# Performance work log

Hardware: AMD Instinct MI355X
Metric: run time of the kernel (lower is better)

The kernel has to match this reference:

```python
"""Hybrid diffusion / flow-matching backbone: 4 interleaved layers over latent tokens with a context prefix.

Layer i uses token mixer (i mod 2): 0 = differential attention with 2-D axial rotary positions,
1 = short gated convolution (LFM2 style). Every layer is followed by a gated ConvFFN.
All sub-layers are pre-RMSNorm and adaLN-modulated (shift, scale, gate from SiLU(cond) through a
per-layer linear map), with plain residual adds. There is one final RMSNorm.
Context tokens pass through the same layer weights, are modulated by c_ctx, and read only
context tokens. Latent queries attend in one softmax to all latent keys plus all context keys.

Inputs : x (BATCH, SEQ, D_MODEL), c (BATCH, D_MODEL), ctx (BATCH, CTX_LEN, D_MODEL), c_ctx (D_MODEL,)
         plus stacked per-layer weights (see setup_inputs).
Output : (BATCH, SEQ, D_MODEL) latent stream after the final RMSNorm.
"""
import math
import jax, jax.numpy as jnp
from jax import lax

D_MODEL = 2048
BATCH = 2
SEQ = 8192
DEPTH = 4

GRID_W = 64
CTX_LEN = 256
N_MIXERS = 2
N_ATTN = (DEPTH + N_MIXERS - 1) // N_MIXERS
N_CONV = DEPTH // N_MIXERS
DIFF_HEADS = 8
HEAD_DIM = 128
V_HEAD_DIM = 2 * HEAD_DIM
QK_WIDTH = DIFF_HEADS * 2 * HEAD_DIM
V_WIDTH = DIFF_HEADS * V_HEAD_DIM
QKV_WIDTH = 2 * QK_WIDTH + V_WIDTH
ROPE_THETA = 10000.0
Q_BLOCK = 128
CONV_W = 3
D_FF = 5632
N_MOD = 6
EPS = 1e-6


def rmsnorm(x, gain=None):
    xf = x.astype(jnp.float32)
    y = (xf * lax.rsqrt(jnp.mean(xf * xf, axis=-1, keepdims=True) + EPS)).astype(x.dtype)
    return y if gain is None else y * gain


def adaln(cond, w_ada, b_ada):
    mod = jax.nn.silu(cond) @ w_ada + b_ada
    return jnp.split(mod, N_MOD, axis=-1)


def modulate(h, shift, scale):
    return h * (1.0 + scale) + shift


def dwconv3(x, w):
    xp = jnp.pad(x, ((0, 0), (1, 1), (0, 0)))
    return xp[:, :-2] * w[0] + xp[:, 1:-1] * w[1] + xp[:, 2:] * w[2]


def axial_rope_tables(n_tokens):
    rows = n_tokens // GRID_W
    row = jnp.repeat(jnp.arange(rows, dtype=jnp.float32), GRID_W)
    col = jnp.tile(jnp.arange(GRID_W, dtype=jnp.float32), rows)
    half = HEAD_DIM // 2
    inv_freq = 1.0 / (ROPE_THETA ** (jnp.arange(0, half, 2, dtype=jnp.float32) / half))
    ang_r = row[:, None] * inv_freq
    ang_c = col[:, None] * inv_freq
    return (jnp.cos(ang_r), jnp.sin(ang_r), jnp.cos(ang_c), jnp.sin(ang_c))


def _rot_half(x, cos, sin):
    x1, x2 = jnp.split(x, 2, axis=-1)
    return jnp.concatenate([x1 * cos - x2 * sin, x2 * cos + x1 * sin], axis=-1)


def apply_axial_rope(x, tables):
    cr, sr, cc, sc = [t[None, :, None, None, :].astype(x.dtype) for t in tables]
    xr, xcol = jnp.split(x, 2, axis=-1)
    return jnp.concatenate([_rot_half(xr, cr, sr), _rot_half(xcol, cc, sc)], axis=-1)


def diff_attn_core(q, k, v, lam):
    s = jnp.einsum('bqhid,bkhid->bhiqk', q, k) * (HEAD_DIM ** -0.5)
    p = jax.nn.softmax(s.astype(jnp.float32), axis=-1)
    a = p[:, :, 0] - lam * p[:, :, 1]
    return jnp.einsum('bhqk,bkhe->bqhe', a.astype(v.dtype), v)


def latent_diff_attn(q, k_all, v_all, lam):
    b, t = q.shape[0], q.shape[1]
    nb = t // Q_BLOCK
    qb = q.reshape(b, nb, Q_BLOCK, DIFF_HEADS, 2, HEAD_DIM).transpose(1, 0, 2, 3, 4, 5)
    out = lax.map(lambda qblk: diff_attn_core(qblk, k_all, v_all, lam), qb)
    return out.transpose(1, 0, 2, 3, 4).reshape(b, t, DIFF_HEADS, V_HEAD_DIM)


def diff_head_out(o, subln_gain, lam_init, w_o):
    o = rmsnorm(o, subln_gain) * (1.0 - lam_init)
    return o.reshape(o.shape[0], o.shape[1], V_WIDTH) @ w_o


def split_qk(y, t):
    b = y.shape[0]
    return y.reshape(b, t, DIFF_HEADS, 2, HEAD_DIM)


def diff_attn_mixer(hl, hc, w_qkv, w_o, lq1, lk1, lq2, lk2, subln_gain, lam_init, rope_tables, need_ctx_out):
    b, t = hl.shape[0], hl.shape[1]
    lc = hc.shape[1]
    lam = (jnp.exp(jnp.sum(lq1.astype(jnp.float32) * lk1.astype(jnp.float32)))
           - jnp.exp(jnp.sum(lq2.astype(jnp.float32) * lk2.astype(jnp.float32))) + lam_init)
    yl = hl @ w_qkv
    ql = apply_axial_rope(split_qk(yl[..., :QK_WIDTH], t), rope_tables)
    kl = apply_axial_rope(split_qk(yl[..., QK_WIDTH:2 * QK_WIDTH], t), rope_tables)
    vl = yl[..., 2 * QK_WIDTH:].reshape(b, t, DIFF_HEADS, V_HEAD_DIM)
    if need_ctx_out:
        yc = hc @ w_qkv
        qc = split_qk(yc[..., :QK_WIDTH], lc)
        kv_c = yc[..., QK_WIDTH:]
    else:
        kv_c = hc @ w_qkv[:, QK_WIDTH:]
    kc = split_qk(kv_c[..., :QK_WIDTH], lc)
    vc = kv_c[..., QK_WIDTH:].reshape(b, lc, DIFF_HEADS, V_HEAD_DIM)
    k_all = jnp.concatenate([kl, kc], axis=1)
    v_all = jnp.concatenate([vl, vc], axis=1)
    out_l = diff_head_out(latent_diff_attn(ql, k_all, v_all, lam), subln_gain, lam_init, w_o)
    out_c = None
    if need_ctx_out:
        out_c = diff_head_out(diff_attn_core(qc, kc, vc, lam), subln_gain, lam_init, w_o)
    return out_l, out_c


def short_conv_mixer(h, w_in, conv_w, w_out):
    y = h @ w_in
    gb, gc, xv = jnp.split(y, 3, axis=-1)
    return (gb * dwconv3(gc * xv, conv_w)) @ w_out


def conv_ffn(h, w_up, conv_w, w_down):
    u = dwconv3(h @ w_up, conv_w)
    g, v = jnp.split(u, 2, axis=-1)
    return (jax.nn.silu(g) * v) @ w_down


def setup_inputs(seed: int = 0) -> dict:
    key = jax.random.key(seed)
    ks = jax.random.split(key, 24)
    f32 = jnp.float32
    nrm = lambda k, shape, s: jax.random.normal(k, shape, f32) * s
    d = D_MODEL
    return {
        "x": nrm(ks[0], (BATCH, SEQ, d), 1.0),
        "c": nrm(ks[1], (BATCH, d), 1.0),
        "ctx": nrm(ks[2], (BATCH, CTX_LEN, d), 1.0),
        "c_ctx": nrm(ks[3], (d,), 1.0),
        "w_ada": nrm(ks[4], (DEPTH, d, N_MOD * d), 0.5 * d ** -0.5),
        "b_ada": nrm(ks[5], (DEPTH, N_MOD * d), 0.02),
        "attn_w_qkv": nrm(ks[6], (N_ATTN, d, QKV_WIDTH), d ** -0.5),
        "attn_w_o": nrm(ks[7], (N_ATTN, V_WIDTH, d), V_WIDTH ** -0.5),
        "attn_lambda_q1": nrm(ks[8], (N_ATTN, HEAD_DIM), 0.1),
        "attn_lambda_k1": nrm(ks[9], (N_ATTN, HEAD_DIM), 0.1),
        "attn_lambda_q2": nrm(ks[10], (N_ATTN, HEAD_DIM), 0.1),
        "attn_lambda_k2": nrm(ks[11], (N_ATTN, HEAD_DIM), 0.1),
        "attn_subln_gain": 1.0 + nrm(ks[12], (N_ATTN, V_HEAD_DIM), 0.02),
        "sconv_w_in": nrm(ks[13], (N_CONV, d, 3 * d), d ** -0.5),
        "sconv_conv": nrm(ks[14], (N_CONV, CONV_W, d), CONV_W ** -0.5),
        "sconv_w_out": nrm(ks[15], (N_CONV, d, d), d ** -0.5),
        "ffn_w_up": nrm(ks[16], (DEPTH, d, 2 * D_FF), d ** -0.5),
        "ffn_conv": nrm(ks[17], (DEPTH, CONV_W, 2 * D_FF), CONV_W ** -0.5),
        "ffn_w_down": nrm(ks[18], (DEPTH, D_FF, d), D_FF ** -0.5),
        "final_gain": 1.0 + nrm(ks[19], (d,), 0.02),
    }


def reference(x, c, ctx, c_ctx, w_ada, b_ada, attn_w_qkv, attn_w_o, attn_lambda_q1, attn_lambda_k1,
              attn_lambda_q2, attn_lambda_k2, attn_subln_gain, sconv_w_in, sconv_conv, sconv_w_out,
              ffn_w_up, ffn_conv, ffn_w_down, final_gain):
    n_tokens = x.shape[1]
    rope_tables = axial_rope_tables(n_tokens)
    last_attn = max(i for i in range(DEPTH) if i % N_MIXERS == 0)
    xl, xc = x, ctx
    for i in range(DEPTH):
        ctx_update = i < last_attn
        ctx_read = i <= last_attn and i % N_MIXERS == 0
        sh1, sc1, g1, sh2, sc2, g2 = [m[:, None, :] for m in adaln(c, w_ada[i], b_ada[i])]
        hl = modulate(rmsnorm(xl), sh1, sc1)
        if ctx_update or ctx_read:
            csh1, csc1, cg1, csh2, csc2, cg2 = adaln(c_ctx, w_ada[i], b_ada[i])
            hc = modulate(rmsnorm(xc), csh1, csc1)
        if i % N_MIXERS == 0:
            a = i // N_MIXERS
            lam_init = 0.8 - 0.6 * math.exp(-0.3 * i)
            yl, yc = diff_attn_mixer(hl, hc, attn_w_qkv[a], attn_w_o[a], attn_lambda_q1[a], attn_lambda_k1[a],
                                     attn_lambda_q2[a], attn_lambda_k2[a], attn_subln_gain[a], lam_init,
                                     rope_tables, ctx_update)
        else:
            j = i // N_MIXERS
            yl = short_conv_mixer(hl, sconv_w_in[j], sconv_conv[j], sconv_w_out[j])
            if ctx_update:
                yc = short_conv_mixer(hc, sconv_w_in[j], sconv_conv[j], sconv_w_out[j])
        xl = xl + g1 * yl
        xl = xl + g2 * conv_ffn(modulate(rmsnorm(xl), sh2, sc2), ffn_w_up[i], ffn_conv[i], ffn_w_down[i])
        if ctx_update:
            xc = xc + cg1 * yc
            xc = xc + cg2 * conv_ffn(modulate(rmsnorm(xc), csh2, csc2), ffn_w_up[i], ffn_conv[i], ffn_w_down[i])
    return rmsnorm(xl, final_gain)
```

## Files before the change

### kernel.hip

```cpp
#include <hip/hip_runtime.h>
#include <hip/hip_bf16.h>
#include <cstdio>
#include <cstdint>

#ifndef MK_PER_PHASE
#define MK_PER_PHASE 0
#endif

constexpr int DM = 2048, NBATCH = 2, SEQ = 8192, CTXL = 256, DEPTH = 4;
constexpr int ROWS_B = SEQ + CTXL;
constexpr int R = NBATCH * ROWS_B;
constexpr int PAN_B = ROWS_B / 256;
constexpr int NPAN = R / 256;
constexpr int QKVW = 6144, DFF = 5632, UPW = 2 * DFF, NMODW = 6 * DM;
constexpr float EPS = 1e-6f;
constexpr int NWAVES = 8;

__constant__ float INV_FREQ[32] = {1.f, 0.749894202f, 0.562341332f, 0.421696514f, 0.316227764f, 0.237137392f, 0.177827939f, 0.133352146f, 0.100000001f, 0.0749894157f, 0.0562341288f,
    0.0421696492f, 0.0316227786f, 0.0237137359f, 0.0177827943f, 0.0133352149f, 0.00999999978f, 0.00749894232f, 0.00562341325f, 0.00421696482f, 0.00316227786f, 0.00237137382f, 0.00177827943f,
    0.00133352145f, 0.00100000005f, 0.000749894185f, 0.000562341302f, 0.000421696546f, 0.000316227786f, 0.000237137385f, 0.00017782794f, 0.00013335215f};

__device__ __forceinline__ int opaque_tid(int wid_s) { int t = wid_s * 64 + (int)__builtin_amdgcn_mbcnt_hi(~0u, __builtin_amdgcn_mbcnt_lo(~0u, 0u)); asm volatile("" : "+v"(t)); return t; }

template <int X> __device__ __forceinline__ float swz_xor(float v) { return __builtin_bit_cast(float, __builtin_amdgcn_ds_swizzle(__builtin_bit_cast(int, v), (X << 10) | 0x1f)); }
__device__ __forceinline__ float half_sum32(float v) { v += swz_xor<1>(v); v += swz_xor<2>(v); v += swz_xor<4>(v); v += swz_xor<8>(v); v += swz_xor<16>(v); return v; }

namespace pg8 {
#define PG8_LAS __attribute__((address_space(3)))
typedef unsigned short bf16_t;
typedef short bf16x8 __attribute__((ext_vector_type(8)));
typedef float f32x4 __attribute__((ext_vector_type(4)));
typedef float f32x2 __attribute__((ext_vector_type(2)));
typedef unsigned u32x4 __attribute__((ext_vector_type(4)));
constexpr int BM = 256, BK = 64, HALF = 128, HTB = HALF * BK * 2  , STAGE_BYTES = 8 * HTB, NXCD = 8;

__host__ __device__ __forceinline__ int lds_byte(int r, int c) { const int st = (r >> 4) * 2 + (c >> 5), rr = r & 15, cc = c & 31, ob = rr * 64 + cc * 2; return st * 1024 + (ob ^ (((ob >> 9) & 1) << 5)); }
__host__ __device__ __forceinline__ void stage_rc(int b, int& R_, int& C_) { const int st = b / 1024, sb = b % 1024, swz = sb ^ (((sb >> 9) & 1) << 5); R_ = (st >> 1) * 16 + swz / 64; C_ = (st & 1) * 32 + (swz % 64) / 2; }
__host__ __device__ __forceinline__ int perm32(int rho) { const int n = rho >> 4, i = rho & 15; return 8 * (i >> 2) + 4 * n + (i & 3); }

struct Unit { int pm, pn, k0, nt, kpart, swap; };
struct Gemm { const bf16_t* A; const bf16_t* Bt; int K; };

struct PanelOrder {
    int nM, nN, nwg, G, c, ktiles, cfg;
    __device__ __forceinline__ void init(int nM_, int nN_, int G_, int c_, int skip_, int ktiles_, int ksplit_ = 0, int wgm_ = 4, int vswap_ = 0) { nM = nM_; nN = nN_; nwg = nM * nN; G = G_; c = c_; ktiles = ktiles_; cfg = skip_ | (ksplit_ << 4) | (wgm_ << 8) | (vswap_ << 16); }
    __device__ __forceinline__ bool next(int i, Unit& u) const {
        const int skip = cfg & 15, ksplit = (cfg >> 4) & 15, WGM = (cfg >> 8) & 255, vswap = cfg >> 16;
        const long L = (long)i * G + c;
        if (L >= nwg) { const int sidx = (int)(L - nwg); if (sidx >= 2 * nN * ksplit) return false;
            const int ts = sidx / ksplit, kp = sidx % ksplit, per = ktiles / ksplit;
            u.pm = (ts < nN) ? 32 : 65; u.pn = (ts < nN) ? ts : ts - nN; u.k0 = kp * per; u.nt = per; u.kpart = kp; u.swap = (vswap && u.pn >= vswap) ? 1 : 0; return true; }
        int wgid = (int)L; { const int q = nwg / NXCD, r = nwg % NXCD, xcd = wgid % NXCD, off = wgid / NXCD; wgid = (xcd < r ? xcd * (q + 1) : r * (q + 1) + (xcd - r) * q) + off; }
        const int nig = WGM * nN, gid = wgid / nig, fm = gid * WGM, gsz = (nM - fm) < WGM ? (nM - fm) : WGM;
        int pm = fm + ((wgid % nig) % gsz); u.pn = (wgid % nig) / gsz;
        if (skip) pm += (pm >= 32) ? 1 : 0;
        u.pm = pm; u.k0 = 0; u.nt = ktiles; u.kpart = -1; u.swap = (vswap && u.pn >= vswap) ? 1 : 0; return true;
    }
    __device__ __forceinline__ void a_ready(const Unit&) const {}
    __device__ __forceinline__ void done(const Unit&) const {}
};

__device__ __forceinline__ unsigned cvt_pk_bf16(float lo, float hi) { unsigned r; asm volatile("v_cvt_pk_bf16_f32 %0, %1, %2" : "=v"(r) : "v"(lo), "v"(hi)); return r; }

struct EpiStoreBf16 {
    static constexpr bool PERM = true, AFTER_DRAIN = false, SIMPLE_STORE = true;
    bf16_t* O; int ldc;
    __device__ __forceinline__ void operator()(const f32x4 (&acc)[2][2][4][2], const Unit& u, int wr, int wc, int fr, int fq) const {
        const int row0 = u.pm * BM + wr * 64 + fr; const int col0 = u.pn * BM + wc * 32 + 8 * fq;
#pragma unroll
        for (int ai = 0; ai < 2; ++ai)
#pragma unroll
            for (int m = 0; m < 4; ++m) { bf16_t* rowp = O + (size_t)(row0 + ai * HALF + m * 16) * ldc + col0;
#pragma unroll
                for (int bj = 0; bj < 2; ++bj) { const f32x4 v0 = acc[ai][bj][m][0], v1 = acc[ai][bj][m][1];
                    u32x4 w; w.x = cvt_pk_bf16(v0[0], v0[1]); w.y = cvt_pk_bf16(v0[2], v0[3]); w.z = cvt_pk_bf16(v1[0], v1[1]); w.w = cvt_pk_bf16(v1[2], v1[3]);
                    *(u32x4*)(rowp + bj * HALF) = w; } }
    }
};
__device__ __forceinline__ unsigned pk4_fp8(float a, float b, float c, float d) {
    int w = __builtin_amdgcn_cvt_pk_fp8_f32(a, b, 0, false); w = __builtin_amdgcn_cvt_pk_fp8_f32(c, d, w, true); return (unsigned)w; }
typedef unsigned u32x2 __attribute__((ext_vector_type(2)));
struct EpiQKV {
    static constexpr bool PERM = true, AFTER_DRAIN = false, SIMPLE_STORE = true;
    unsigned char* Q8; const float* rope; unsigned char* KT; unsigned char* VT; int wid0;
    __device__ __forceinline__ void operator()(const f32x4 (&acc)[2][2][4][2], const Unit& u, int wr_, int wc_, int fr_, int fq_) const {
        const int tid_ = opaque_tid(wid0), wid_ = __builtin_amdgcn_readfirstlane(tid_ >> 6), lane_ = tid_ & 63, wr = wid_ >> 2, wc = wid_ & 3, fr = lane_ & 15, fq = lane_ >> 4;
        (void)wr_; (void)wc_; (void)fr_; (void)fq_;
        const int pp = u.pm % PAN_B, bb = u.pm / PAN_B;
        if (u.swap) {
            const int hh_ = u.pn - 16;
#pragma unroll
            for (int ai = 0; ai < 2; ++ai)
#pragma unroll
                for (int m = 0; m < 4; ++m) { const int vc = ai * HALF + wr * 64 + m * 16 + fr, cb = vc >> 5, nn = vc & 31;
#pragma unroll
                    for (int bj = 0; bj < 2; ++bj) { const int jt = pp * 4 + 2 * bj + (wc >> 1), f = wc & 1;
                        unsigned char* img = VT + ((size_t)((bb * 8 + hh_) * 132 + jt) * 16384 + (size_t)(cb * 2048 + f * 1024 + 4 * fq));
                        const f32x4 v0 = acc[ai][bj][m][0], v1 = acc[ai][bj][m][1];
                        *(unsigned*)(img + nn * 16) = pk4_fp8(v0[0], v0[1], v0[2], v0[3]);
                        *(unsigned*)(img + (nn + 32) * 16) = pk4_fp8(v1[0], v1[1], v1[2], v1[3]); } }
            return; }
        const bool do_rope = (pp != 32);
        const int t0 = pp * 256 + wr * 64 + fr; const int f0 = 16 * (wc & 1) + 4 * fq;
        const int cl = wc * 32 + 8 * fq;
#pragma unroll
        for (int ai = 0; ai < 2; ++ai)
#pragma unroll
            for (int m = 0; m < 4; ++m) { const int rowu = u.pm * BM + ai * HALF + wr * 64 + m * 16 + fr;
                const int jt = pp * 4 + 2 * ai + wr, kr = 16 * m + fr;
                f32x4 cs0 = (f32x4){1.f, 0.f, 1.f, 0.f}, cs1 = cs0;
                if (do_rope) { const int t = t0 + ai * HALF + m * 16; const int pos = (wc < 2) ? (t >> 6) : (t & 63);
                    const f32x4* cp = (const f32x4*)(rope + (size_t)(pos * 32 + f0) * 2); cs0 = cp[0]; cs1 = cp[1]; }
#pragma unroll
                for (int bj = 0; bj < 2; ++bj) { const f32x4 v0 = acc[ai][bj][m][0], v1 = acc[ai][bj][m][1];
                    const float a0 = v0[0] * cs0[0] - v0[1] * cs0[1], a1 = v0[1] * cs0[0] + v0[0] * cs0[1];
                    const float a2 = v0[2] * cs0[2] - v0[3] * cs0[3], a3 = v0[3] * cs0[2] + v0[2] * cs0[3];
                    const float b0 = v1[0] * cs1[0] - v1[1] * cs1[1], b1 = v1[1] * cs1[0] + v1[0] * cs1[1];
                    const float b2 = v1[2] * cs1[2] - v1[3] * cs1[3], b3 = v1[3] * cs1[2] + v1[2] * cs1[3];
                    constexpr float SQC = 0.3570958286295132f;
                    u32x2 w; w.x = pk4_fp8(a0 * SQC, a1 * SQC, a2 * SQC, a3 * SQC); w.y = pk4_fp8(b0 * SQC, b1 * SQC, b2 * SQC, b3 * SQC);
                    unsigned char* dst;
                    if (u.pn < 8) dst = Q8 + (size_t)rowu * DM + u.pn * BM + bj * HALF + cl;
                    else { const int hs = (u.pn - 8) * 2 + bj;
                        dst = KT + ((size_t)((bb * 16 + hs) * 132 + jt) * 8192 + (size_t)((((kr >> 5) * 2 + (cl >> 6)) * 2 + ((cl >> 4) & 1)) * 1024 + ((kr & 31) + 32 * ((cl >> 5) & 1)) * 16 + (cl & 15))); }
                    *(u32x2*)dst = w; } }
    }
};
struct EpiResidual {
    static constexpr bool PERM = false, AFTER_DRAIN = false, SIMPLE_STORE = false;
    float* X; const float* gate3; int gstride; const float* xin; const float* cin; float* slab; const float* zeros;
    __device__ __forceinline__ void operator()(const f32x4 (&acc)[2][2][4][2], const Unit& u, int wr, int wc, int fr, int fq) const {
        const int pp = u.pm % PAN_B, bb = u.pm / PAN_B; const int set = (pp == 32) ? 2 : bb;
        const float* g = gate3 + (size_t)set * gstride;
        const int col0 = u.pn * BM + wc * 32 + 4 * fq;
        f32x4 gv[2][2];
#pragma unroll
        for (int bj = 0; bj < 2; ++bj)
#pragma unroll
            for (int n = 0; n < 2; ++n) gv[bj][n] = *(const f32x4*)(g + col0 + bj * HALF + n * 16);
        const bool part = u.kpart >= 0;
        float* dstb = part ? slab + ((size_t)u.kpart * 512 + (size_t)bb * 256) * DM : X + (size_t)u.pm * BM * DM;
        const float* srcb = part ? zeros : (xin ? ((pp == 32) ? cin + (size_t)bb * CTXL * DM : xin + (size_t)(bb * SEQ + pp * 256) * DM) : X + (size_t)u.pm * BM * DM);
        const size_t sstr = part ? 0 : DM;
#pragma unroll
        for (int ai = 0; ai < 2; ++ai)
#pragma unroll
            for (int m = 0; m < 4; ++m) { const int rr = ai * HALF + wr * 64 + m * 16 + fr; float* rowp = dstb + (size_t)rr * DM + col0; const float* rowb = srcb + (size_t)rr * sstr + col0;
#pragma unroll
                for (int bj = 0; bj < 2; ++bj)
#pragma unroll
                    for (int n = 0; n < 2; ++n) { const f32x4 x = *(const f32x4*)(rowb + bj * HALF + n * 16); *(f32x4*)(rowp + bj * HALF + n * 16) = x + gv[bj][n] * acc[ai][bj][m][n]; }
                if (m & 1) asm volatile("" ::: "memory"); }
// ... 150 lines not shown
    const int aoff = lds_byte(wr * 64 + fr, fq * 8), boff = lds_byte(wc * 32 + fr, fq * 8);
#define PG8_SA(b, h) (((b) * 2 + (h)) * HTB)
#define PG8_SB(b, h) ((4 + (b) * 2 + (h)) * HTB)
#define PG8_STAGE(bufoff, gbase, voff) do { _Pragma("unroll") for (int _i = 0; _i < 2; ++_i) \
        __builtin_amdgcn_global_load_lds((const unsigned*)(((const char*)(gbase) + _i * rstep64) + (voff)), (PG8_LAS unsigned*)(lds + (bufoff) + ldsw + _i * 8192), 16, 0, 0); } while (0)
#define PG8_LDA(dst, b, h) do { if constexpr (FP8) { _Pragma("unroll") for (int m = 0; m < 4; ++m) { dst##8[m].lo = *(const PG8_LAS v4i_*)(lds + PG8_SA(b, h) + aoff + m * 2048); dst##8[m].hi = *(const PG8_LAS v4i_*)(lds + PG8_SA(b, h) + aoff + m * 2048 + 1024); } } \
        else { _Pragma("unroll") for (int m = 0; m < 4; ++m) _Pragma("unroll") for (int k = 0; k < 2; ++k) dst[m][k] = *(const PG8_LAS bf16x8*)(lds + PG8_SA(b, h) + aoff + m * 2048 + k * 1024); } } while (0)
#define PG8_LDB(dst, b, h) do { if constexpr (FP8) { _Pragma("unroll") for (int n = 0; n < 2; ++n) { dst##8[n].lo = *(const PG8_LAS v4i_*)(lds + PG8_SB(b, h) + boff + n * 2048); dst##8[n].hi = *(const PG8_LAS v4i_*)(lds + PG8_SB(b, h) + boff + n * 2048 + 1024); } } \
        else { _Pragma("unroll") for (int n = 0; n < 2; ++n) _Pragma("unroll") for (int k = 0; k < 2; ++k) dst[n][k] = *(const PG8_LAS bf16x8*)(lds + PG8_SB(b, h) + boff + n * 2048 + k * 1024); } } while (0)
#define PG8_MMA(ai, bj, At, Bt) do { __builtin_amdgcn_s_setprio(1); \
        if constexpr (FP8) { _Pragma("unroll") for (int m = 0; m < 4; ++m) _Pragma("unroll") for (int n = 0; n < 2; ++n) \
                acc[ai][bj][m][n] = __builtin_amdgcn_mfma_scale_f32_16x16x128_f8f6f4(Bt##8[n], At##8[m], acc[ai][bj][m][n], 0, 0, 0, 0, 0, 0); } \
        else { _Pragma("unroll") for (int m = 0; m < 4; ++m) _Pragma("unroll") for (int n = 0; n < 2; ++n) _Pragma("unroll") for (int k = 0; k < 2; ++k) \
            acc[ai][bj][m][n] = __builtin_amdgcn_mfma_f32_16x16x32_bf16(Bt[n][k], At[m][k], acc[ai][bj][m][n], 0, 0, 0); } \
        __builtin_amdgcn_s_setprio(0); } while (0)
#define PG8_WAIT_V(n) asm volatile("s_waitcnt vmcnt(" #n ")" ::: "memory")
#define PG8_WAIT_L(n) asm volatile("s_waitcnt lgkmcnt(" #n ")" ::: "memory")
#define PG8_BAR __builtin_amdgcn_s_barrier()
#define PG8_SCHED __builtin_amdgcn_sched_barrier(0)
    Unit cur, nxt; int ui = 0;
    if (!S.next(0, cur)) return;
    f32x4 acc[2][2][4][2];
#pragma unroll
    for (int a = 0; a < 2; ++a)
#pragma unroll
        for (int b = 0; b < 2; ++b)
#pragma unroll
            for (int m = 0; m < 4; ++m)
#pragma unroll
                for (int n = 0; n < 2; ++n) acc[a][b][m][n] = (f32x4){0.f, 0.f, 0.f, 0.f};
    bf16x8 At[4][2], B0[2][2], B1[2][2];
    typedef int v8i_ __attribute__((ext_vector_type(8))); typedef int v4i_ __attribute__((ext_vector_type(4)));
    v8i_ At8[4], B08[2], B18[2];
    const char* cA = (cur.swap ? (const char*)g.Bt + (size_t)cur.pn * tstep : (const char*)g.A + (size_t)cur.pm * tstep) + (size_t)cur.k0 * kstep;
    const char* cB = (cur.swap ? (const char*)g.A + (size_t)cur.pm * tstep : (const char*)g.Bt + (size_t)cur.pn * tstep) + (size_t)cur.k0 * kstep;
    nt = cur.nt;
    S.a_ready(cur);
    if constexpr (SP2) {
        PG8_STAGE(PG8_SB(0, 0), cB, voffB); PG8_STAGE(PG8_SB(0, 1), cB + hstep, voffB); PG8_STAGE(PG8_SA(0, 0), cA, voffA); PG8_STAGE(PG8_SA(0, 1), cA + hstep, voffA);
        if (wr == 1) PG8_BAR;
        PG8_WAIT_V(2); PG8_BAR;
        PG8_STAGE(PG8_SB(1, 0), cB + kstep, voffB); PG8_STAGE(PG8_SA(1, 0), cA + kstep, voffA); PG8_STAGE(PG8_SB(1, 1), cB + hstep + kstep, voffB);
        PG8_WAIT_V(6); PG8_BAR;
    } else {
        PG8_STAGE(PG8_SB(0, 0), cB, voffB); PG8_STAGE(PG8_SA(0, 0), cA, voffA); PG8_STAGE(PG8_SB(0, 1), cB + hstep, voffB); PG8_STAGE(PG8_SA(0, 1), cA + hstep, voffA);
        if (wr == 1) PG8_BAR;
        PG8_WAIT_V(4); PG8_BAR;
        PG8_STAGE(PG8_SB(1, 0), cB + kstep, voffB); PG8_STAGE(PG8_SA(1, 0), cA + kstep, voffA); PG8_STAGE(PG8_SB(1, 1), cB + hstep + kstep, voffB);
        PG8_WAIT_V(6); PG8_BAR;
    }
    for (;;) {
        const bool has_next = S.next(ui + 1, nxt);
        const char* nA = has_next ? (nxt.swap ? (const char*)g.Bt + (size_t)nxt.pn * tstep : (const char*)g.A + (size_t)nxt.pm * tstep) + (size_t)nxt.k0 * kstep : cA;
        const char* nB = has_next ? (nxt.swap ? (const char*)g.A + (size_t)nxt.pm * tstep : (const char*)g.Bt + (size_t)nxt.pn * tstep) + (size_t)nxt.k0 * kstep : cB;
        for (int t = 0; t < nt; t += 2) {
            const bool last = (t == nt - 2);
            const char* a1 = cA + (size_t)(t + 1) * kstep;
            const char* a2 = last ? nA : cA + (size_t)(t + 2) * kstep; const char* b2 = last ? nB : cB + (size_t)(t + 2) * kstep;
            const char* a3 = a2 + kstep; const char* b3 = b2 + kstep;
            if (last && has_next) S.a_ready(nxt);
            if constexpr (SP2) {
            PG8_LDB(B0, 0, 0); PG8_LDB(B1, 0, 1); PG8_SCHED; PG8_LDA(At, 0, 0); PG8_STAGE(PG8_SA(1, 1), a1 + hstep, voffA);
            PG8_WAIT_V(8); PG8_WAIT_L(0); PG8_BAR; PG8_MMA(0, 0, At, B0); PG8_MMA(0, 1, At, B1); PG8_BAR; PG8_SCHED;
            PG8_LDA(At, 0, 1); PG8_STAGE(PG8_SB(0, 0), b2, voffB); PG8_STAGE(PG8_SB(0, 1), b2 + hstep, voffB); PG8_STAGE(PG8_SA(0, 0), a2, voffA);
            PG8_WAIT_V(8); PG8_WAIT_L(0); PG8_BAR; PG8_MMA(1, 0, At, B0); PG8_MMA(1, 1, At, B1); PG8_BAR; PG8_SCHED;
            PG8_LDB(B0, 1, 0); PG8_LDB(B1, 1, 1); PG8_SCHED; PG8_LDA(At, 1, 0); PG8_STAGE(PG8_SA(0, 1), a2 + hstep, voffA);
            PG8_WAIT_V(8); PG8_WAIT_L(0); PG8_BAR; PG8_MMA(0, 0, At, B0); PG8_MMA(0, 1, At, B1); PG8_BAR; PG8_SCHED;
            PG8_LDA(At, 1, 1); PG8_STAGE(PG8_SB(1, 0), b3, voffB); PG8_STAGE(PG8_SB(1, 1), b3 + hstep, voffB); PG8_STAGE(PG8_SA(1, 0), a3, voffA);
            PG8_WAIT_V(8); PG8_WAIT_L(0); PG8_BAR; PG8_MMA(1, 0, At, B0); PG8_MMA(1, 1, At, B1); PG8_BAR; PG8_SCHED;
            } else {
            PG8_LDB(B0, 0, 0); PG8_SCHED; PG8_LDA(At, 0, 0); PG8_STAGE(PG8_SA(1, 1), a1 + hstep, voffA);
            PG8_WAIT_L(8); PG8_BAR; PG8_WAIT_L(0); PG8_MMA(0, 0, At, B0); PG8_BAR; PG8_SCHED;
            PG8_LDB(B1, 0, 1); PG8_STAGE(PG8_SB(0, 0), b2, voffB);
            PG8_BAR; PG8_WAIT_L(0); PG8_MMA(0, 1, At, B1); PG8_BAR;
            PG8_LDA(At, 0, 1); PG8_STAGE(PG8_SA(0, 0), a2, voffA);
            PG8_BAR; PG8_WAIT_L(0); PG8_MMA(1, 0, At, B0); PG8_BAR; PG8_SCHED;
            PG8_STAGE(PG8_SB(0, 1), b2 + hstep, voffB);
            PG8_WAIT_V(6); PG8_BAR; PG8_MMA(1, 1, At, B1); PG8_BAR;
            PG8_LDB(B0, 1, 0); PG8_SCHED; PG8_LDA(At, 1, 0); PG8_STAGE(PG8_SA(0, 1), a2 + hstep, voffA);
            PG8_WAIT_L(8); PG8_BAR; PG8_WAIT_L(0); PG8_MMA(0, 0, At, B0); PG8_BAR; PG8_SCHED;
            PG8_LDB(B1, 1, 1); PG8_STAGE(PG8_SB(1, 0), b3, voffB);
            PG8_BAR; PG8_WAIT_L(0); PG8_MMA(0, 1, At, B1); PG8_BAR;
            PG8_LDA(At, 1, 1); PG8_STAGE(PG8_SA(1, 0), a3, voffA);
            PG8_BAR; PG8_WAIT_L(0); PG8_MMA(1, 0, At, B0); PG8_BAR; PG8_SCHED;
            PG8_STAGE(PG8_SB(1, 1), b3 + hstep, voffB);
            PG8_WAIT_V(6); PG8_BAR; PG8_MMA(1, 1, At, B1); PG8_BAR;
            }
        }
        if constexpr (ALIGN_EPI) { if (wr == 0) PG8_BAR; }
        if constexpr (!Epi::AFTER_DRAIN) { E(acc, cur, wr, wc, fr, fq);
            S.done(cur); }
        if (!has_next) break;
#pragma unroll
        for (int a = 0; a < 2; ++a)
#pragma unroll
            for (int b = 0; b < 2; ++b)
#pragma unroll
                for (int m = 0; m < 4; ++m)
#pragma unroll
                    for (int n = 0; n < 2; ++n) acc[a][b][m][n] = (f32x4){0.f, 0.f, 0.f, 0.f};
        cur = nxt; cA = nA; cB = nB; ++ui; nt = cur.nt;
        if constexpr (ALIGN_EPI) { if (wr == 1) PG8_BAR; }
    }
    PG8_WAIT_V(0);
    if constexpr (!ALIGN_EPI) { if (wr == 0) PG8_BAR; }
    PG8_BAR;
#undef PG8_SA
#undef PG8_SB
#undef PG8_STAGE
#undef PG8_LDA
#undef PG8_LDB
#undef PG8_MMA
#undef PG8_WAIT_V
#undef PG8_WAIT_L
#undef PG8_BAR
#undef PG8_SCHED
}
}

namespace att {
using bf16 = __hip_bfloat16;
constexpr int D = 128, NW = 8, QBLK = 32, KVBLK = 64;
constexpr float SCALE = 0.088388347648318440f;
constexpr float THR = 8.f;
constexpr int LDQ = QKVW, LDK = QKVW, LDO = 2048;
// ... 375 lines not shown
#define F_WUP ((bf16r*)(F.ws + WS_WUP))
#define F_WDN ((bf16r*)(F.ws + WS_WDN))
#define F_H ((bf16r*)(F.ws + WS_H))
#define F_QKV ((bf16r*)(F.ws + WS_QKV))
#define F_Y ((bf16r*)(F.ws + WS_Y))
#define F_ACT ((bf16r*)(F.ws + WS_ACT))
#define F_YE ((float*)(F.ws + WS_YE))
#define F_SLAB ((float*)(F.ws + WS_SLAB))
#define F_PE ((float*)(F.ws + WS_PE))
#define F_GB ((bf16r*)(F.ws + WS_QKV))
#define F_CZ ((bf16r*)(F.ws + WS_QKV + 66 * MiB))

__device__ __forceinline__ unsigned pk4f8(float a, float b, float c, float d) { int w = __builtin_amdgcn_cvt_pk_fp8_f32(a, b, 0, false); w = __builtin_amdgcn_cvt_pk_fp8_f32(c, d, w, true); return (unsigned)w; }
__device__ __forceinline__ void p0_transpose_item(const float* W, int K, int N, bf16r* WT, int permk, LAS float* scr, int item, int lane, bool fp8out = false) {
    const int nblk = N / 64, kb = item / nblk, nb = item % nblk, k0 = 64 * kb, n0 = 64 * nb;
    const float* src = W + (size_t)(k0 + (lane >> 4)) * N + n0 + 4 * (lane & 15);
    LAS float* sdst = scr + (lane >> 4) * 65 + 4 * (lane & 15);
#pragma unroll
    for (int h = 0; h < 2; ++h) { f32x4 v[8];
#pragma unroll
        for (int i = 0; i < 8; ++i) v[i] = *(const GAS f32x4*)(src + (size_t)(4 * (8 * h + i)) * N);
#pragma unroll
        for (int i = 0; i < 8; ++i) { LAS float* d = sdst + 4 * (8 * h + i) * 65; d[0] = v[i].x; d[1] = v[i].y; d[2] = v[i].z; d[3] = v[i].w; } }
    asm volatile("s_waitcnt lgkmcnt(0)" ::: "memory");
    const int c = lane & 7;
    const bool il = (permk == 1) && (n0 < 4096);
    int db = n0;
    if (permk == 2) { const bool isv = n0 >= DFF; const int c0 = isv ? n0 - DFF : n0; db = (c0 >> 7) * 256 + (c0 & 127) + (isv ? 128 : 0); }
    if (permk == 3) { if (n0 < DM) db = 2 * DM + n0; else { const bool isx = n0 >= 2 * DM; const int c0 = n0 - (isx ? 2 * DM : DM); db = (c0 >> 7) * 256 + (c0 & 127) + (isx ? 128 : 0); } }
#pragma unroll
    for (int j = 0; j < 8; ++j) { const int n = (lane >> 3) + 8 * j; const LAS float* s = scr + (8 * c) * 65 + n;
        v4u o; o.x = pk2(s[0 * 65], s[1 * 65]); o.y = pk2(s[2 * 65], s[3 * 65]); o.z = pk2(s[4 * 65], s[5 * 65]); o.w = pk2(s[6 * 65], s[7 * 65]);
        const int nd = il ? (2 * (n & 31) + (n >> 5)) : n;
        if (fp8out) { v2u o8; o8.x = pk4f8(s[0 * 65], s[1 * 65], s[2 * 65], s[3 * 65]); o8.y = pk4f8(s[4 * 65], s[5 * 65], s[6 * 65], s[7 * 65]);
            *(GAS v2u*)((unsigned char*)WT + (size_t)(db + nd) * K + k0 + 8 * c) = o8; }
        else *(GAS v4u*)(WT + (size_t)(db + nd) * K + k0 + 8 * c) = o; }
    asm volatile("s_waitcnt lgkmcnt(0)" ::: "memory");
}
typedef float f32x3u __attribute__((ext_vector_type(3), aligned(4)));
__device__ __forceinline__ void p0_prologue(Frame& F) {
    REFRESH(F);
    {
        LAS float* ssl = (LAS float*)F.lds;
        LAS float* red = (LAS float*)(F.lds + 24576);
        for (int idx = F.tid; idx < 3 * DM; idx += NWAVES * 64) { const int set = idx / DM, k = idx % DM; const float v = (set < 2) ? F_c[set * DM + k] : F_c_ctx[k]; ssl[idx] = v / (1.f + __expf(-v)); }
        __syncthreads();
        for (int item = blockIdx.x; item < 256; item += F.G) {
            const int layer = item >> 6, chunk = item & 63, n0 = chunk * 192;
            const float* Wp = F_w_ada + (size_t)layer * DM * NMODW + n0 + 3 * F.lane;
            float acc[3][3];
#pragma unroll
            for (int s = 0; s < 3; ++s)
#pragma unroll
                for (int j = 0; j < 3; ++j) acc[s][j] = 0.f;
            const int kbeg = F.wave * 256;
            for (int k = kbeg; k < kbeg + 256; k += 8) {
                f32x3u w[8];
#pragma unroll
                for (int q = 0; q < 8; ++q) w[q] = *(const f32x3u*)(Wp + (size_t)(k + q) * NMODW);
#pragma unroll
                for (int q = 0; q < 8; ++q) { const float s0 = ssl[k + q], s1 = ssl[DM + k + q], s2 = ssl[2 * DM + k + q];
#pragma unroll
                    for (int j = 0; j < 3; ++j) { acc[0][j] += s0 * w[q][j]; acc[1][j] += s1 * w[q][j]; acc[2][j] += s2 * w[q][j]; } }
            }
#pragma unroll
            for (int s = 0; s < 3; ++s)
#pragma unroll
                for (int j = 0; j < 3; ++j) red[(F.wave * 9 + s * 3 + j) * 64 + F.lane] = acc[s][j];
            __syncthreads();
            for (int idx = F.tid; idx < 9 * 64; idx += NWAVES * 64) { const int q = idx >> 6, l = idx & 63, set = q / 3, j = q % 3; float sum = 0.f;
#pragma unroll
                for (int w = 0; w < 8; ++w) sum += red[(w * 9 + q) * 64 + l];
                const int col = n0 + 3 * l + j;
                F_MOD[(size_t)(layer * 3 + set) * NMODW + col] = sum + F_b_ada[layer * NMODW + col]; }
            __syncthreads();
        }
    }
    const int gw = F.vcu * NWAVES + F.wave, NGW = F.G * NWAVES;
    {
        LAS float* scr = (LAS float*)(F.lds + F.wave * 16640);
        constexpr int I_QKV = 32 * 96, I_SQ = 32 * 32, I_UP = 32 * 176, I_DN = 88 * 32;
        constexpr int E0 = 2 * I_QKV, E1 = E0 + 2 * I_SQ, E2 = E1 + 2 * I_QKV, E3 = E2 + 2 * I_SQ, E4 = E3 + 4 * I_UP, E5 = E4 + 4 * I_DN;
        for (int it = gw; it < E5; it += NGW) {
            if (it < E0) { const int m = it / I_QKV, r = it % I_QKV; p0_transpose_item(F_w_qkv + (size_t)m * DM * QKVW, DM, QKVW, F_WQKV + (size_t)m * QKVW * DM, 1, scr, r, F.lane); }
            else if (it < E1) { const int q = it - E0, m = q / I_SQ, r = q % I_SQ; p0_transpose_item(F_w_o + (size_t)m * DM * DM, DM, DM, F_WO + (size_t)m * DM * DM, 0, scr, r, F.lane); }
            else if (it < E2) { const int q = it - E1, m = q / I_QKV, r = q % I_QKV; p0_transpose_item(F_w_in + (size_t)m * DM * QKVW, DM, QKVW, F_WIN + (size_t)m * QKVW * DM, 3, scr, r, F.lane); }
            else if (it < E3) { const int q = it - E2, m = q / I_SQ, r = q % I_SQ; p0_transpose_item(F_w_out + (size_t)m * DM * DM, DM, DM, F_WOUT + (size_t)m * DM * DM, 0, scr, r, F.lane); }
            else if (it < E4) { const int q = it - E3, m = q / I_UP, r = q % I_UP; p0_transpose_item(F_w_up + (size_t)m * DM * UPW, DM, UPW, F_WUP + (size_t)m * UPW * DM, 2, scr, r, F.lane); }
            else { const int q = it - E4, m = q / I_DN, r = q % I_DN; p0_transpose_item(F_w_dn + (size_t)m * DFF * DM, DFF, DM, F_WDN + (size_t)m * DM * DFF, 0, scr, r, F.lane); }
        }
    }
    {
        const int gt = gw * 64 + F.lane;
        if (gt < 128 * 32) { const int pos = gt >> 5, f = gt & 31; const float angf = (float)pos * INV_FREQ[f]; const double a = (double)angf;
            const double TWO_PI = 6.283185307179586476925286766559; double r = a - TWO_PI * __builtin_rint(a / TWO_PI);
            const double r2 = r * r; double sn = 0.0, cs = 0.0;
            double ts = r, tc = 1.0;
#pragma unroll 1
            for (int i = 0; i < 14; ++i) { cs += tc; sn += ts; tc = -tc * r2 / (double)((2 * i + 1) * (2 * i + 2)); ts = -ts * r2 / (double)((2 * i + 2) * (2 * i + 3)); }
            F_ROPE[2 * gt] = (float)cs; F_ROPE[2 * gt + 1] = (float)sn; }
    }
}

__device__ __forceinline__ const float* norm_src(Frame& F, int u, bool from_input) {
    if (from_input) { const int b = u / ROWS_B, w = u % ROWS_B; return (w < SEQ) ? F_x + (size_t)(b * SEQ + w) * DM : F_ctx + (size_t)(b * CTXL + (w - SEQ)) * DM; }
    return F_X + (size_t)u * DM;
}
__device__ __forceinline__ void norm_mod_phase(Frame& F, int layer, int which, bool skip_ctx, bool from_input = false, int nslab = 0, bool ctx_from_input = false, bool fp8out = false) {
    REFRESH(F);
    const int gw = F.vcu * NWAVES + F.wave, NGW = F.G * NWAVES;
    f32x4 v[8], vn[8];
    if (gw < R) { const GAS f32x4* xr = (const GAS f32x4*)norm_src(F, gw, from_input || (ctx_from_input && (gw % ROWS_B) >= SEQ)) + F.lane;
#pragma unroll
        for (int j = 0; j < 8; ++j) v[j] = xr[64 * j]; }
    for (int u = gw; u < R; u += NGW) {
        const int un = u + NGW;
        if (un < R) { const GAS f32x4* xr = (const GAS f32x4*)norm_src(F, un, from_input || (ctx_from_input && (un % ROWS_B) >= SEQ)) + F.lane;
// ... 136 lines not shown
    REFRESH(F);
    F.G = gridDim.x; { const int bx = blockIdx.x; F.vcu = (F.G % 8 == 0) ? (bx % 8) * (F.G / 8) + bx / 8 : bx; }
    unsigned char* ws = args.ws; F.ws = ws; F.a = &args;
    volatile LAS unsigned* MISC = (volatile LAS unsigned*)(F.lds + MISC_OFF);
    for (int u = F.tid; u < (LDS_BYTES - MISC_OFF) / 4; u += NWAVES * 64) MISC[u] = 0u;
    __syncthreads();
    const int lo = args.ph_lo, hi = args.ph_hi; (void)lo; (void)hi;
#if MK_PER_PHASE
    XcdBarrier bar; bar.bar = nullptr; bar.x = 0; bar.st = nullptr;
#define GRID_BAR() do { } while (0)
#else
    XcdBarrier bar = xcd_barrier_post((unsigned*)(ws + WS_CTL) + CW_BAR, MISC + 8);
#define GRID_BAR() xcd_barrier(bar)
#endif
#if MK_PER_PHASE
#define IN(k) (lo <= (k) && (k) < hi)
#else
#define IN(k) true
#endif
#define SEAM(k) do { if (IN(k) && IN((k) + 1)) GRID_BAR(); } while (0)

    if (IN(0)) { p0_prologue(F); }
    SEAM(0);

#pragma unroll 1
    for (int layer = 0; layer < DEPTH; ++layer) {
        const int pb = 1 + layer * PH_PER_LAYER;
        const bool ctx_update = layer < 2;
        const bool lat_only = !ctx_update;
        const int nMl = lat_only ? 64 : NPAN;
        if ((layer & 1) == 0) {
            const int a = layer >> 1;
            const float lam_init = (layer == 0) ? 0.2f : 0.4707130183435842f;
            if (IN(pb + 0)) norm_mod_phase(F, layer, 0, false, layer == 0, (layer == 2) ? 4 : 0);
            SEAM(pb + 0);
            if (IN(pb + 1)) { pg8::Gemm g{F_H, F_WQKV + (size_t)a * QKVW * DM, DM}; pg8::PanelOrder S; S.init(64, QKVW / 256, F.G, (int)blockIdx.x, 1, DM / 64, 1, 4, 16);
                pg8::EpiQKV E{(unsigned char*)F_QKV, F_ROPE, (unsigned char*)F_KT, (unsigned char*)F_VT, F.wid0};
                pg8::gemm_phase<pg8::EpiQKV, pg8::PanelOrder, true, true>(F.lds, g, S, E, F.wid0); }
            SEAM(pb + 1);

#ifndef NO_ATTN
            if (IN(pb + 2)) { attn_phase(F, ctx_update, a, lam_init, (char*)lds); __syncthreads(); }
#endif
            SEAM(pb + 2);
            if (IN(pb + 4)) { pg8::Gemm g{F_H, F_WO + (size_t)a * DM * DM, DM}; pg8::PanelOrder S; S.init(64, DM / 256, F.G, (int)blockIdx.x, 1, DM / 64, ctx_update ? 4 : 0);
                pg8::EpiResidual E{F_X, F_MOD + (size_t)(layer * 3) * NMODW + 2 * DM, NMODW, (layer == 0) ? F_x : nullptr, F_ctx, F_SLAB, (const float*)(F.ws + WS_CTL + 32768)};
                pg8::gemm_phase<pg8::EpiResidual, pg8::PanelOrder, true, true>(F.lds, g, S, E, F.wid0); }
            SEAM(pb + 4);
        } else {
            const int j = layer >> 1;
            if (IN(pb + 0)) norm_mod_phase(F, layer, 0, lat_only, false, (layer == 1) ? 4 : 0);
            SEAM(pb + 0);
            if (IN(pb + 1)) { pg8::Gemm g{F_H, F_WIN + (size_t)j * QKVW * DM, DM}; pg8::PanelOrder S; S.init(64, QKVW / 256, F.G, (int)blockIdx.x, 1, DM / 64, ctx_update ? 1 : 0);
                pg8::EpiSconv E{F_GB, F_CZ, F_PE, F_sconv + (size_t)j * 3 * DM, (PG8_LAS float*)(F.lds + RING_BYTES)};
                pg8::gemm_phase<pg8::EpiSconv, pg8::PanelOrder, true, true>(F.lds, g, S, E, F.wid0); }
            SEAM(pb + 1);
            if (IN(pb + 2)) sconv_gate_phase(F, j, lat_only);
            SEAM(pb + 2);
            if (IN(pb + 4)) { pg8::Gemm g{F_H, F_WOUT + (size_t)j * DM * DM, DM}; pg8::PanelOrder S; S.init(64, DM / 256, F.G, (int)blockIdx.x, 1, DM / 64, ctx_update ? 4 : 0);
                pg8::EpiResidual E{F_X, F_MOD + (size_t)(layer * 3) * NMODW + 2 * DM, NMODW, (layer == 0) ? F_x : nullptr, F_ctx, F_SLAB, (const float*)(F.ws + WS_CTL + 32768)};
                pg8::gemm_phase<pg8::EpiResidual, pg8::PanelOrder, true, true>(F.lds, g, S, E, F.wid0); }
            SEAM(pb + 4);
        }
        if (IN(pb + 5)) norm_mod_phase(F, layer, 1, lat_only, false, (layer <= 1) ? 4 : 0, layer == 0);
        SEAM(pb + 5);
        if (IN(pb + 6)) { pg8::Gemm g{F_H, F_WUP + (size_t)layer * UPW * DM, DM}; pg8::PanelOrder S; S.init(64, UPW / 256, F.G, (int)blockIdx.x, 1, DM / 64, ctx_update ? 1 : 0);
            pg8::EpiConvGate E{F_ACT, F_YE, F_fconv + (size_t)layer * 3 * UPW, (PG8_LAS float*)(F.lds + RING_BYTES)};
            pg8::gemm_phase<pg8::EpiConvGate, pg8::PanelOrder, true, true>(F.lds, g, S, E, F.wid0); }
        SEAM(pb + 6);
        if (IN(pb + 7)) ffn_fix_phase(F, layer, lat_only);
        SEAM(pb + 7);
// ... 44 lines not shown
```

Baseline: 9.000 ms.

## Switch QKV projection to FP8 GEMM with residual-split V weights

The attention QKV projection now runs as an FP8 GEMM. Weights are scaled by 64 and stored as FP8. For the V columns a second FP8 residual (hi/lo split) is stored, and those tiles are accumulated in two parts, so the V output stays more accurate. A new QkvOrder scheduler maps Q/K tiles, paired V part tiles and context panel tiles. It skips the epilogue on the first part and keeps the accumulator for the second part. The aim is to cut GEMM time with faster FP8 MFMA, at the cost of extra scheduler complexity and some accuracy loss on Q/K.

```diff
diff --git a/kernel.hip b/kernel.hip
--- a/kernel.hip
+++ b/kernel.hip
@@ -38,7 +38,7 @@
 __host__ __device__ __forceinline__ void stage_rc(int b, int& R_, int& C_) { const int st = b / 1024, sb = b % 1024, swz = sb ^ (((sb >> 9) & 1) << 5); R_ = (st >> 1) * 16 + swz / 64; C_ = (st & 1) * 32 + (swz % 64) / 2; }
 __host__ __device__ __forceinline__ int perm32(int rho) { const int n = rho >> 4, i = rho & 15; return 8 * (i >> 2) + 4 * n + (i & 3); }
 
-struct Unit { int pm, pn, k0, nt, kpart, swap; };
+struct Unit { int pm, pn, k0, nt, kpart, swap, part, pnb; };
 struct Gemm { const bf16_t* A; const bf16_t* Bt; int K; };
 
 struct PanelOrder {
@@ -49,12 +49,37 @@
         const long L = (long)i * G + c;
         if (L >= nwg) { const int sidx = (int)(L - nwg); if (sidx >= 2 * nN * ksplit) return false;
             const int ts = sidx / ksplit, kp = sidx % ksplit, per = ktiles / ksplit;
-            u.pm = (ts < nN) ? 32 : 65; u.pn = (ts < nN) ? ts : ts - nN; u.k0 = kp * per; u.nt = per; u.kpart = kp; u.swap = (vswap && u.pn >= vswap) ? 1 : 0; return true; }
+            u.pm = (ts < nN) ? 32 : 65; u.pn = (ts < nN) ? ts : ts - nN; u.k0 = kp * per; u.nt = per; u.kpart = kp; u.swap = (vswap && u.pn >= vswap) ? 1 : 0; u.part = 0; u.pnb = u.pn; return true; }
         int wgid = (int)L; { const int q = nwg / NXCD, r = nwg % NXCD, xcd = wgid % NXCD, off = wgid / NXCD; wgid = (xcd < r ? xcd * (q + 1) : r * (q + 1) + (xcd - r) * q) + off; }
         const int nig = WGM * nN, gid = wgid / nig, fm = gid * WGM, gsz = (nM - fm) < WGM ? (nM - fm) : WGM;
         int pm = fm + ((wgid % nig) % gsz); u.pn = (wgid % nig) / gsz;
         if (skip) pm += (pm >= 32) ? 1 : 0;
-        u.pm = pm; u.k0 = 0; u.nt = ktiles; u.kpart = -1; u.swap = (vswap && u.pn >= vswap) ? 1 : 0; return true;
+        u.pm = pm; u.k0 = 0; u.nt = ktiles; u.kpart = -1; u.swap = (vswap && u.pn >= vswap) ? 1 : 0; u.part = 0; u.pnb = u.pn; return true;
+    }
+    __device__ __forceinline__ void a_ready(const Unit&) const {}
+    __device__ __forceinline__ void done(const Unit&) const {}
+};
+
+struct QkvOrder {
+    int G, c;
+    __device__ __forceinline__ static void map(int nN, int L, int& pm, int& pn) {
+        const int nwg = 64 * nN; int wgid = L; { const int q = nwg / NXCD, xcd = wgid % NXCD, off = wgid / NXCD; wgid = xcd * q + off; }
+        const int nig = 4 * nN; pm = (wgid / nig) * 4 + ((wgid % nig) & 3); pn = (wgid % nig) >> 2; pm += (pm >= 32) ? 1 : 0;
+    }
+    __device__ __forceinline__ bool next(int i, Unit& u) const {
+        u.k0 = 0; u.nt = DM / 128; u.kpart = -1;
+        const int nq = (1024 - c + G - 1) / G, nv = (512 - c + G - 1) / G;
+        if (i < nq) { map(16, i * G + c, u.pm, u.pn); u.swap = 0; u.part = 0; u.pnb = u.pn; return true; }
+        i -= nq;
+        if (i < 2 * nv) { int pn; map(8, (i >> 1) * G + c, u.pm, pn); u.pn = 16 + pn; u.swap = 1; u.part = 1 + (i & 1); u.pnb = u.pn + ((i & 1) ? 8 : 0); return true; }
+        i -= 2 * nv;
+        for (int x = c; x < 48; x += G) {
+            const int nu = (x < 32) ? 1 : 2;
+            if (i < nu) { if (x < 32) { u.pm = (x < 16) ? 32 : 65; u.pn = x & 15; u.swap = 0; u.part = 0; u.pnb = u.pn; }
+                          else { const int y = x - 32; u.pm = (y < 8) ? 32 : 65; u.pn = 16 + (y & 7); u.swap = 1; u.part = 1 + i; u.pnb = u.pn + (i ? 8 : 0); }
+                          return true; }
+            i -= nu; }
+        return false;
     }
     __device__ __forceinline__ void a_ready(const Unit&) const {}
     __device__ __forceinline__ void done(const Unit&) const {}
@@ -97,8 +122,9 @@
                     for (int bj = 0; bj < 2; ++bj) { const int jt = pp * 4 + 2 * bj + (wc >> 1), f = wc & 1;
                         unsigned char* img = VT + ((size_t)((bb * 8 + hh_) * 132 + jt) * 16384 + (size_t)(cb * 2048 + f * 1024 + 4 * fq));
                         const f32x4 v0 = acc[ai][bj][m][0], v1 = acc[ai][bj][m][1];
-                        *(unsigned*)(img + nn * 16) = pk4_fp8(v0[0], v0[1], v0[2], v0[3]);
-                        *(unsigned*)(img + (nn + 32) * 16) = pk4_fp8(v1[0], v1[1], v1[2], v1[3]); } }
+                        constexpr float IW = 1.f / 64.f;
+                        *(unsigned*)(img + nn * 16) = pk4_fp8(v0[0] * IW, v0[1] * IW, v0[2] * IW, v0[3] * IW);
+                        *(unsigned*)(img + (nn + 32) * 16) = pk4_fp8(v1[0] * IW, v1[1] * IW, v1[2] * IW, v1[3] * IW); } }
             return; }
         const bool do_rope = (pp != 32);
         const int t0 = pp * 256 + wr * 64 + fr; const int f0 = 16 * (wc & 1) + 4 * fq;
@@ -117,7 +143,7 @@
                     const float a2 = v0[2] * cs0[2] - v0[3] * cs0[3], a3 = v0[3] * cs0[2] + v0[2] * cs0[3];
                     const float b0 = v1[0] * cs1[0] - v1[1] * cs1[1], b1 = v1[1] * cs1[0] + v1[0] * cs1[1];
                     const float b2 = v1[2] * cs1[2] - v1[3] * cs1[3], b3 = v1[3] * cs1[2] + v1[2] * cs1[3];
-                    constexpr float SQC = 0.3570958286295132f;
+                    constexpr float SQC = 0.3570958286295132f / 64.f;
                     u32x2 w; w.x = pk4_fp8(a0 * SQC, a1 * SQC, a2 * SQC, a3 * SQC); w.y = pk4_fp8(b0 * SQC, b1 * SQC, b2 * SQC, b3 * SQC);
                     unsigned char* dst;
                     if (u.pn < 8) dst = Q8 + (size_t)rowu * DM + u.pn * BM + bj * HALF + cl;
@@ -334,8 +360,8 @@
     bf16x8 At[4][2], B0[2][2], B1[2][2];
     typedef int v8i_ __attribute__((ext_vector_type(8))); typedef int v4i_ __attribute__((ext_vector_type(4)));
     v8i_ At8[4], B08[2], B18[2];
-    const char* cA = (cur.swap ? (const char*)g.Bt + (size_t)cur.pn * tstep : (const char*)g.A + (size_t)cur.pm * tstep) + (size_t)cur.k0 * kstep;
-    const char* cB = (cur.swap ? (const char*)g.A + (size_t)cur.pm * tstep : (const char*)g.Bt + (size_t)cur.pn * tstep) + (size_t)cur.k0 * kstep;
+    const char* cA = (cur.swap ? (const char*)g.Bt + (size_t)cur.pnb * tstep : (const char*)g.A + (size_t)cur.pm * tstep) + (size_t)cur.k0 * kstep;
+    const char* cB = (cur.swap ? (const char*)g.A + (size_t)cur.pm * tstep : (const char*)g.Bt + (size_t)cur.pnb * tstep) + (size_t)cur.k0 * kstep;
     nt = cur.nt;
     S.a_ready(cur);
     if constexpr (SP2) {
@@ -353,8 +379,8 @@
     }
     for (;;) {
         const bool has_next = S.next(ui + 1, nxt);
-        const char* nA = has_next ? (nxt.swap ? (const char*)g.Bt + (size_t)nxt.pn * tstep : (const char*)g.A + (size_t)nxt.pm * tstep) + (size_t)nxt.k0 * kstep : cA;
-        const char* nB = has_next ? (nxt.swap ? (const char*)g.A + (size_t)nxt.pm * tstep : (const char*)g.Bt + (size_t)nxt.pn * tstep) + (size_t)nxt.k0 * kstep : cB;
+        const char* nA = has_next ? (nxt.swap ? (const char*)g.Bt + (size_t)nxt.pnb * tstep : (const char*)g.A + (size_t)nxt.pm * tstep) + (size_t)nxt.k0 * kstep : cA;
+        const char* nB = has_next ? (nxt.swap ? (const char*)g.A + (size_t)nxt.pm * tstep : (const char*)g.Bt + (size_t)nxt.pnb * tstep) + (size_t)nxt.k0 * kstep : cB;
         for (int t = 0; t < nt; t += 2) {
             const bool last = (t == nt - 2);
             const char* a1 = cA + (size_t)(t + 1) * kstep;
@@ -390,9 +416,10 @@
             }
         }
         if constexpr (ALIGN_EPI) { if (wr == 0) PG8_BAR; }
-        if constexpr (!Epi::AFTER_DRAIN) { E(acc, cur, wr, wc, fr, fq);
+        if constexpr (!Epi::AFTER_DRAIN) { if (cur.part != 1) E(acc, cur, wr, wc, fr, fq);
             S.done(cur); }
         if (!has_next) break;
+        if (nxt.part != 2)
 #pragma unroll
         for (int a = 0; a < 2; ++a)
 #pragma unroll
@@ -834,8 +861,15 @@
     for (int j = 0; j < 8; ++j) { const int n = (lane >> 3) + 8 * j; const LAS float* s = scr + (8 * c) * 65 + n;
         v4u o; o.x = pk2(s[0 * 65], s[1 * 65]); o.y = pk2(s[2 * 65], s[3 * 65]); o.z = pk2(s[4 * 65], s[5 * 65]); o.w = pk2(s[6 * 65], s[7 * 65]);
         const int nd = il ? (2 * (n & 31) + (n >> 5)) : n;
-        if (fp8out) { v2u o8; o8.x = pk4f8(s[0 * 65], s[1 * 65], s[2 * 65], s[3 * 65]); o8.y = pk4f8(s[4 * 65], s[5 * 65], s[6 * 65], s[7 * 65]);
-            *(GAS v2u*)((unsigned char*)WT + (size_t)(db + nd) * K + k0 + 8 * c) = o8; }
+        if (fp8out) { constexpr float WS = 64.f;
+            v2u o8; o8.x = pk4f8(WS * s[0 * 65], WS * s[1 * 65], WS * s[2 * 65], WS * s[3 * 65]); o8.y = pk4f8(WS * s[4 * 65], WS * s[5 * 65], WS * s[6 * 65], WS * s[7 * 65]);
+            *(GAS v2u*)((unsigned char*)WT + (size_t)(db + nd) * K + k0 + 8 * c) = o8;
+            if (permk == 1 && n0 >= 4096) {
+                float r[8];
+#pragma unroll
+                for (int q = 0; q < 8; ++q) r[q] = WS * s[q * 65] - __builtin_amdgcn_cvt_f32_fp8((int)((q < 4 ? o8.x : o8.y) >> (8 * (q & 3))), 0);
+                v2u l8; l8.x = pk4f8(r[0], r[1], r[2], r[3]); l8.y = pk4f8(r[4], r[5], r[6], r[7]);
+                *(GAS v2u*)((unsigned char*)WT + (size_t)(db + nd + 2048) * K + k0 + 8 * c) = l8; } }
         else *(GAS v4u*)(WT + (size_t)(db + nd) * K + k0 + 8 * c) = o; }
     asm volatile("s_waitcnt lgkmcnt(0)" ::: "memory");
 }
@@ -884,7 +918,7 @@
         constexpr int I_QKV = 32 * 96, I_SQ = 32 * 32, I_UP = 32 * 176, I_DN = 88 * 32;
         constexpr int E0 = 2 * I_QKV, E1 = E0 + 2 * I_SQ, E2 = E1 + 2 * I_QKV, E3 = E2 + 2 * I_SQ, E4 = E3 + 4 * I_UP, E5 = E4 + 4 * I_DN;
         for (int it = gw; it < E5; it += NGW) {
-            if (it < E0) { const int m = it / I_QKV, r = it % I_QKV; p0_transpose_item(F_w_qkv + (size_t)m * DM * QKVW, DM, QKVW, F_WQKV + (size_t)m * QKVW * DM, 1, scr, r, F.lane); }
+            if (it < E0) { const int m = it / I_QKV, r = it % I_QKV; p0_transpose_item(F_w_qkv + (size_t)m * DM * QKVW, DM, QKVW, (bf16r*)((unsigned char*)F_WQKV + (size_t)m * 8192 * DM), 1, scr, r, F.lane, true);   }
             else if (it < E1) { const int q = it - E0, m = q / I_SQ, r = q % I_SQ; p0_transpose_item(F_w_o + (size_t)m * DM * DM, DM, DM, F_WO + (size_t)m * DM * DM, 0, scr, r, F.lane); }
             else if (it < E2) { const int q = it - E1, m = q / I_QKV, r = q % I_QKV; p0_transpose_item(F_w_in + (size_t)m * DM * QKVW, DM, QKVW, F_WIN + (size_t)m * QKVW * DM, 3, scr, r, F.lane); }
             else if (it < E3) { const int q = it - E2, m = q / I_SQ, r = q % I_SQ; p0_transpose_item(F_w_out + (size_t)m * DM * DM, DM, DM, F_WOUT + (size_t)m * DM * DM, 0, scr, r, F.lane); }
@@ -1087,11 +1121,11 @@
         if ((layer & 1) == 0) {
             const int a = layer >> 1;
             const float lam_init = (layer == 0) ? 0.2f : 0.4707130183435842f;
-            if (IN(pb + 0)) norm_mod_phase(F, layer, 0, false, layer == 0, (layer == 2) ? 4 : 0);
+            if (IN(pb + 0)) norm_mod_phase(F, layer, 0, false, layer == 0, (layer == 2) ? 4 : 0, false, true);
             SEAM(pb + 0);
-            if (IN(pb + 1)) { pg8::Gemm g{F_H, F_WQKV + (size_t)a * QKVW * DM, DM}; pg8::PanelOrder S; S.init(64, QKVW / 256, F.G, (int)blockIdx.x, 1, DM / 64, 1, 4, 16);
+            if (IN(pb + 1)) { pg8::Gemm g{F_H, (const pg8::bf16_t*)((const unsigned char*)F_WQKV + (size_t)a * 8192 * DM), DM}; pg8::QkvOrder S{F.G, (int)blockIdx.x};
                 pg8::EpiQKV E{(unsigned char*)F_QKV, F_ROPE, (unsigned char*)F_KT, (unsigned char*)F_VT, F.wid0};
-                pg8::gemm_phase<pg8::EpiQKV, pg8::PanelOrder, true, true>(F.lds, g, S, E, F.wid0); }
+                pg8::gemm_phase<pg8::EpiQKV, pg8::QkvOrder, true, true, true>(F.lds, g, S, E, F.wid0); }
             SEAM(pb + 1);
 
 #ifndef NO_ATTN
```

Measured after the change: 8.782 ms. 2.4% less time.
